# Kernel optimization log

Measured on AMD Instinct MI355X. Metric: run time of the kernel, lower is better.

Reference implementation:

```python
"""Hybrid decoder layer: post-norm DeepNorm macaron block whose token-mixing sub-layer runs two parallel branches
(sliding-window GQA with attention sinks, and a Mamba-2 SSD mixer) on the same normalised input, merged Griffin-style by
per-channel sigmoid gates, then one output projection.

Inputs : x (BATCH, SEQ, D_MODEL) float32 plus per-layer parameters stacked along a leading DEPTH axis.
Output : (BATCH, SEQ, D_MODEL).
"""
import math
import jax, jax.numpy as jnp
from jax import lax

D_MODEL = 1024
BATCH = 2
SEQ = 8192
DEPTH = 1

N_Q_HEADS = 16
N_KV_HEADS = 4
HEAD_DIM = 64
WINDOW = 128
ATTN_BLOCK = 128
ATTN_Q = N_Q_HEADS * HEAD_DIM
ATTN_KV = N_KV_HEADS * HEAD_DIM
SSM_EXPAND = 2
D_INNER = SSM_EXPAND * D_MODEL
SSM_HEAD_DIM = 64
N_SSM_HEADS = D_INNER // SSM_HEAD_DIM
N_SSM_GROUPS = 4
HEADS_PER_GROUP = N_SSM_HEADS // N_SSM_GROUPS
D_STATE = 128
CONV_WIDTH = 4
CHUNK = 128
CONV_DIM = D_INNER + 2 * N_SSM_GROUPS * D_STATE
OFF_Q = 0
OFF_K = OFF_Q + ATTN_Q
OFF_V = OFF_K + ATTN_KV
OFF_Z = OFF_V + ATTN_KV
OFF_XBC = OFF_Z + D_INNER
OFF_DT = OFF_XBC + CONV_DIM
OFF_GA = OFF_DT + N_SSM_HEADS
OFF_GS = OFF_GA + D_MODEL
D_IN_PROJ = OFF_GS + D_MODEL
D_FF = 2816
FFN_RES_WEIGHT = 0.5
LN_EPS = 1e-5
RMS_EPS = 1e-5
DEEPNORM_ALPHA = (2.0 * DEPTH) ** 0.25
DEEPNORM_BETA = (8.0 * DEPTH) ** -0.25


def layer_norm(x, g, b):
    xf = x.astype(jnp.float32)
    mu = jnp.mean(xf, axis=-1, keepdims=True)
    var = jnp.mean(jnp.square(xf - mu), axis=-1, keepdims=True)
    y = (xf - mu) * lax.rsqrt(var + LN_EPS)
    return (y * g.astype(jnp.float32) + b.astype(jnp.float32)).astype(x.dtype)


def swiglu(x, w_gate, w_up, w_down):
    return (jax.nn.silu(x @ w_gate) * (x @ w_up)) @ w_down


def causal_depthwise_conv(u, w, b):
    y = lax.conv_general_dilated(u, w[:, None, :], window_strides=(1,), padding=[(CONV_WIDTH - 1, 0)],
                                 dimension_numbers=("NWC", "WIO", "NWC"), feature_group_count=u.shape[-1])
    return y + b


def sliding_window_sink_attention(q, k, v, sinks):
    b, s = q.shape[0], q.shape[1]
    nb = s // ATTN_BLOCK
    rep = N_Q_HEADS // N_KV_HEADS
    qb = q.reshape(b, nb, ATTN_BLOCK, N_KV_HEADS, rep, HEAD_DIM)
    kb = k.reshape(b, nb, ATTN_BLOCK, N_KV_HEADS, HEAD_DIM)
    vb = v.reshape(b, nb, ATTN_BLOCK, N_KV_HEADS, HEAD_DIM)

    def with_prev(t):
        prev = jnp.pad(t, ((0, 0), (1, 0), (0, 0), (0, 0), (0, 0)))[:, :-1]
        return jnp.concatenate([prev, t], axis=2)

    kk, vv = with_prev(kb), with_prev(vb)
    scores = jnp.einsum("bnqgrd,bnkgd->bngrqk", qb, kk).astype(jnp.float32) * (HEAD_DIM ** -0.5)
    qi = jnp.arange(ATTN_BLOCK)[:, None] + ATTN_BLOCK
    kj = jnp.arange(2 * ATTN_BLOCK)[None, :]
    diff = qi - kj
    band = (diff >= 0) & (diff < WINDOW)
    in_cur = jnp.arange(2 * ATTN_BLOCK) >= ATTN_BLOCK
    mask = band[None] & ((jnp.arange(nb)[:, None, None] > 0) | in_cur[None, None, :])
    scores = jnp.where(mask[None, :, None, None], scores, -jnp.inf)
    sink = sinks.astype(jnp.float32).reshape(N_KV_HEADS, rep)[None, None, :, :, None, None]
    sink = jnp.broadcast_to(sink, scores.shape[:-1] + (1,))
    probs = jax.nn.softmax(jnp.concatenate([scores, sink], axis=-1), axis=-1)[..., :-1]
    out = jnp.einsum("bngrqk,bnkgd->bnqgrd", probs.astype(v.dtype), vv)
    return out.reshape(b, s, ATTN_Q)


def segsum_exp(a):
    t = a.shape[-1]
    rep = jnp.broadcast_to(a[..., None], a.shape + (t,))
    strict = jnp.tril(jnp.ones((t, t), dtype=bool), -1)
    cs = jnp.cumsum(jnp.where(strict, rep, 0.0), axis=-2)
    incl = jnp.tril(jnp.ones((t, t), dtype=bool), 0)
    return jnp.exp(jnp.where(incl, cs, -jnp.inf))


def ssd_chunked(x, dt, A, B, C):
    b, L = x.shape[0], x.shape[1]
    nc = L // CHUNK
    G, K, P, N = N_SSM_GROUPS, HEADS_PER_GROUP, SSM_HEAD_DIM, D_STATE
    xdt = (x * dt[..., None]).reshape(b, nc, CHUNK, G, K, P)
    dA = (dt * A).reshape(b, nc, CHUNK, G, K).transpose(0, 1, 3, 4, 2)
    Bc = B.reshape(b, nc, CHUNK, G, N)
    Cc = C.reshape(b, nc, CHUNK, G, N)
    A_cum = jnp.cumsum(dA, axis=-1)
    Lmat = segsum_exp(dA)
    CB = jnp.einsum("bclgn,bcsgn->bcgls", Cc, Bc)
    y_diag = jnp.einsum("bcgls,bcgkls,bcsgkp->bclgkp", CB, Lmat, xdt)
    decay_states = jnp.exp(A_cum[..., -1:] - A_cum)
    states = jnp.einsum("bclgn,bcgkl,bclgkp->bcgkpn", Bc, decay_states, xdt)
    chunk_decay = jnp.exp(A_cum[..., -1])

    def step(h, inp):
        s_c, d_c = inp
        return d_c[..., None, None] * h + s_c, h

    h0 = jnp.zeros((b, G, K, P, N), dtype=x.dtype)
    _, prev = lax.scan(step, h0, (jnp.moveaxis(states, 1, 0), jnp.moveaxis(chunk_decay, 1, 0)))
    prev = jnp.moveaxis(prev, 0, 1)
    y_off = jnp.einsum("bclgn,bcgkpn,bcgkl->bclgkp", Cc, prev, jnp.exp(A_cum))
    return (y_diag + y_off).reshape(b, L, G, K, P)


def ssd_branch(z, xbc, dt_raw, conv_w, conv_b, dt_bias, a_log, d_skip, norm_w):
    b, L = z.shape[0], z.shape[1]
    xbc = jax.nn.silu(causal_depthwise_conv(xbc, conv_w, conv_b))
    xs = xbc[..., :D_INNER]
    Bs = xbc[..., D_INNER:D_INNER + N_SSM_GROUPS * D_STATE].reshape(b, L, N_SSM_GROUPS, D_STATE)
    Cs = xbc[..., D_INNER + N_SSM_GROUPS * D_STATE:].reshape(b, L, N_SSM_GROUPS, D_STATE)
    xh = xs.astype(jnp.float32).reshape(b, L, N_SSM_GROUPS, HEADS_PER_GROUP, SSM_HEAD_DIM)
    dt = jax.nn.softplus(dt_raw.astype(jnp.float32) + dt_bias.astype(jnp.float32))
    dt = dt.reshape(b, L, N_SSM_GROUPS, HEADS_PER_GROUP)
    A = -jnp.exp(a_log.astype(jnp.float32)).reshape(N_SSM_GROUPS, HEADS_PER_GROUP)
    y = ssd_chunked(xh, dt, A, Bs.astype(jnp.float32), Cs.astype(jnp.float32))
    y = y + d_skip.astype(jnp.float32).reshape(N_SSM_GROUPS, HEADS_PER_GROUP)[..., None] * xh
    u = (y.reshape(b, L, D_INNER) * jax.nn.silu(z.astype(jnp.float32))).reshape(b, L, N_SSM_GROUPS, -1)
    u = u * lax.rsqrt(jnp.mean(jnp.square(u), axis=-1, keepdims=True) + RMS_EPS)
    u = u.reshape(b, L, D_INNER) * norm_w.astype(jnp.float32)
    return u.astype(z.dtype)


def hybrid_mixer(h, w_in, conv_w, conv_b, dt_bias, a_log, d_skip, ssm_norm_w, sinks, w_attn_branch, w_ssm_branch, w_out):
    b, s = h.shape[0], h.shape[1]
    proj = h @ w_in
    q = proj[..., OFF_Q:OFF_K].reshape(b, s, N_Q_HEADS, HEAD_DIM)
    k = proj[..., OFF_K:OFF_V].reshape(b, s, N_KV_HEADS, HEAD_DIM)
    v = proj[..., OFF_V:OFF_Z].reshape(b, s, N_KV_HEADS, HEAD_DIM)
    z = proj[..., OFF_Z:OFF_XBC]
    xbc = proj[..., OFF_XBC:OFF_DT]
    dt_raw = proj[..., OFF_DT:OFF_GA]
    gate_attn = jax.nn.sigmoid(proj[..., OFF_GA:OFF_GS])
    gate_ssm = jax.nn.sigmoid(proj[..., OFF_GS:])
    y_attn = sliding_window_sink_attention(q, k, v, sinks) @ w_attn_branch
    y_ssm = ssd_branch(z, xbc, dt_raw, conv_w, conv_b, dt_bias, a_log, d_skip, ssm_norm_w) @ w_ssm_branch
    merged = gate_attn * y_attn + gate_ssm * y_ssm
    return merged @ w_out


def _normal(k, shape, scale):
    return jax.random.normal(k, shape, jnp.float32) * scale


def setup_inputs(seed: int = 0) -> dict:
    key = jax.random.key(seed)
    ks = jax.random.split(key, 32)
    ffn_in = D_MODEL ** -0.5
    ffn_out = (D_FF ** -0.5) * DEEPNORM_BETA
    u = jax.random.uniform(ks[10], (DEPTH, N_SSM_HEADS), jnp.float32)
    dt0 = jnp.exp(u * (math.log(0.1) - math.log(0.001)) + math.log(0.001))
    dt_bias = dt0 + jnp.log(-jnp.expm1(-dt0))
    return {
        "x": jax.random.normal(ks[0], (BATCH, SEQ, D_MODEL), jnp.float32),
        "ffn1_w_gate": _normal(ks[1], (DEPTH, D_MODEL, D_FF), ffn_in),
        "ffn1_w_up": _normal(ks[2], (DEPTH, D_MODEL, D_FF), ffn_in),
        "ffn1_w_down": _normal(ks[3], (DEPTH, D_FF, D_MODEL), ffn_out),
        "ln1_g": 1.0 + _normal(ks[4], (DEPTH, D_MODEL), 0.02),
        "ln1_b": _normal(ks[5], (DEPTH, D_MODEL), 0.02),
        "w_in": _normal(ks[6], (DEPTH, D_MODEL, D_IN_PROJ), D_MODEL ** -0.5),
        "conv_w": _normal(ks[7], (DEPTH, CONV_WIDTH, CONV_DIM), CONV_WIDTH ** -0.5),
        "conv_b": _normal(ks[8], (DEPTH, CONV_DIM), 0.02),
        "dt_bias": dt_bias,
        "a_log": jnp.log(jax.random.uniform(ks[11], (DEPTH, N_SSM_HEADS), jnp.float32, 1.0, 16.0)),
        "d_skip": 1.0 + _normal(ks[12], (DEPTH, N_SSM_HEADS), 0.02),
        "ssm_norm_w": 1.0 + _normal(ks[13], (DEPTH, D_INNER), 0.02),
        "sinks": _normal(ks[14], (DEPTH, N_Q_HEADS), 0.5),
        "w_attn_branch": _normal(ks[15], (DEPTH, ATTN_Q, D_MODEL), ATTN_Q ** -0.5),
        "w_ssm_branch": _normal(ks[16], (DEPTH, D_INNER, D_MODEL), D_INNER ** -0.5),
        "w_out": _normal(ks[17], (DEPTH, D_MODEL, D_MODEL), (D_MODEL ** -0.5) * DEEPNORM_BETA),
        "ln2_g": 1.0 + _normal(ks[18], (DEPTH, D_MODEL), 0.02),
        "ln2_b": _normal(ks[19], (DEPTH, D_MODEL), 0.02),
        "ffn2_w_gate": _normal(ks[20], (DEPTH, D_MODEL, D_FF), ffn_in),
        "ffn2_w_up": _normal(ks[21], (DEPTH, D_MODEL, D_FF), ffn_in),
        "ffn2_w_down": _normal(ks[22], (DEPTH, D_FF, D_MODEL), ffn_out),
        "ln3_g": 1.0 + _normal(ks[23], (DEPTH, D_MODEL), 0.02),
        "ln3_b": _normal(ks[24], (DEPTH, D_MODEL), 0.02),
    }


def reference(x, ffn1_w_gate, ffn1_w_up, ffn1_w_down, ln1_g, ln1_b, w_in, conv_w, conv_b, dt_bias, a_log, d_skip,
              ssm_norm_w, sinks, w_attn_branch, w_ssm_branch, w_out, ln2_g, ln2_b, ffn2_w_gate, ffn2_w_up,
              ffn2_w_down, ln3_g, ln3_b):
    for i in range(DEPTH):
        x = layer_norm(DEEPNORM_ALPHA * x + FFN_RES_WEIGHT * swiglu(x, ffn1_w_gate[i], ffn1_w_up[i], ffn1_w_down[i]),
                       ln1_g[i], ln1_b[i])
        mix = hybrid_mixer(x, w_in[i], conv_w[i], conv_b[i], dt_bias[i], a_log[i], d_skip[i], ssm_norm_w[i],
                           sinks[i], w_attn_branch[i], w_ssm_branch[i], w_out[i])
        x = layer_norm(DEEPNORM_ALPHA * x + mix, ln2_g[i], ln2_b[i])
        x = layer_norm(DEEPNORM_ALPHA * x + FFN_RES_WEIGHT * swiglu(x, ffn2_w_gate[i], ffn2_w_up[i], ffn2_w_down[i]),
                       ln3_g[i], ln3_b[i])
    return x
```

## Files before the change

### kernel.hip

```cpp
#include <hip/hip_runtime.h>
#include <hip/hip_cooperative_groups.h>
#include <cstdio>
#include <cstdint>
namespace cg = cooperative_groups;
namespace pg8 {
#define PG8_LAS __attribute__((address_space(3)))
typedef unsigned short bf16_t;
typedef short bf16x8 __attribute__((ext_vector_type(8)));
typedef float f32x4 __attribute__((ext_vector_type(4)));
typedef unsigned u32x4 __attribute__((ext_vector_type(4)));
constexpr int BM = 256, BK = 64, HALF = 128, HTB = HALF * BK * 2  , STAGE_BYTES = 8 * HTB, NXCD = 8, WGM = 8;

__host__ __device__ __forceinline__ int lds_byte(int r, int c) { const int st = (r >> 4) * 2 + (c >> 5), rr = r & 15, cc = c & 31, ob = rr * 64 + cc * 2; return st * 1024 + (ob ^ (((ob >> 9) & 1) << 5)); }
__host__ __device__ __forceinline__ void stage_rc(int b, int& R, int& C) { const int st = b / 1024, sb = b % 1024, swz = sb ^ (((sb >> 9) & 1) << 5); R = (st >> 1) * 16 + swz / 64; C = (st & 1) * 32 + (swz % 64) / 2; }
__host__ __device__ __forceinline__ int perm32(int rho) { const int n = rho >> 4, i = rho & 15; return 8 * (i >> 2) + 4 * n + (i & 3); }

struct Unit { int pm, pn; };
struct Gemm { const bf16_t* A; const bf16_t* Bt; int M, N, K, lda; };

struct StaticOrder {
    int nM, nN, nwg, G, c;
    __host__ __device__ void init(int M, int N, int G_, int c_) { nM = M / BM; nN = N / BM; nwg = nM * nN; G = G_; c = c_; }
    __host__ __device__ bool next(int i, Unit& u) const {
        const long L = (long)i * G + c; if (L >= nwg) return false;
// ... 183 lines not shown
            PG8_WAIT_V(6); PG8_BAR; PG8_MMA(1, 1, At, B1); PG8_BAR;
            }
        }
        if constexpr (ALIGN_EPI) { if (wr == 0) PG8_BAR; }
        if constexpr (!Epi::AFTER_DRAIN) { E(acc, cur, wr, wc, fr, fq); S.done(cur); }
        if (!has_next) break;
#pragma unroll
        for (int a = 0; a < 2; ++a)
#pragma unroll
            for (int b = 0; b < 2; ++b)
#pragma unroll
                for (int m = 0; m < 4; ++m)
#pragma unroll
                    for (int n = 0; n < 2; ++n) acc[a][b][m][n] = (f32x4){0.f, 0.f, 0.f, 0.f};
        cur = nxt; cA = nA; cB = nB; ++ui;
        if constexpr (ALIGN_EPI) { if (wr == 1) PG8_BAR; }
    }
    PG8_WAIT_V(0);
    if constexpr (!ALIGN_EPI) { if (wr == 0) PG8_BAR; }
    PG8_BAR;
    if constexpr (Epi::AFTER_DRAIN) { E.fused(acc, cur, wr, wc, fr, fq, lds, wid, lane); S.done(cur); }
#undef PG8_SA
#undef PG8_SB
#undef PG8_STAGE
#undef PG8_LDA
#undef PG8_LDB
#undef PG8_MMA
#undef PG8_WAIT_V
#undef PG8_WAIT_L
#undef PG8_BAR
#undef PG8_SCHED
}
}

#define LAS __attribute__((address_space(3)))
typedef unsigned short bf16;
typedef float f32x4 __attribute__((ext_vector_type(4)));
typedef short bf16x8 __attribute__((ext_vector_type(8)));
typedef short bf16x4 __attribute__((ext_vector_type(4)));
typedef unsigned u32x4 __attribute__((ext_vector_type(4)));
typedef unsigned u32x2 __attribute__((ext_vector_type(2)));
using pg8::cvtpk; using pg8::bflo; using pg8::bfhi; using pg8::siluf_; using pg8::sigmoidf_;
constexpr int NWAVES = 8, NTHR = 512;
constexpr int M = 16384, MB = 8192, DMODEL = 1024, DFF = 2816;
constexpr int LDP = 8704;
constexpr int PC_Q = 0, PC_Z = 1024, PC_K = 3072, PC_V = 3328, PC_XBC = 3584, PC_GA = 6656, PC_GS = 7680;
constexpr int NPROJ = 8960;
constexpr float LN_EPS = 1e-5f, RMS_EPS = 1e-5f;
constexpr float ALPHA = 1.189207115002721f;
constexpr size_t MiB = 1u << 20;
constexpr size_t WS_CTL = 0, WS_DEC = 512 * 1024, WS_DT = 1 * MiB, WS_WGU = 2 * MiB, WS_WD = 13 * MiB, WS_WIN = 19 * MiB, WS_WCAT = 37 * MiB, WS_WOUT = 43 * MiB, WS_X1F = 45 * MiB, WS_BIG = 109 * MiB, WS_END = 245 * MiB;
constexpr size_t DO_XB = 0, DO_ST = 32 * MiB;
constexpr int LDS_BYTES = 147456;

#define LDS_WAIT() asm volatile("s_waitcnt lgkmcnt(0)" ::: "memory")
#define MFMA16(a, b, c) __builtin_amdgcn_mfma_f32_16x16x32_bf16((a), (b), (c), 0, 0, 0)

__device__ __forceinline__ float wave_sum(float v) {
#pragma unroll
    for (int o = 1; o < 64; o <<= 1) v += __shfl_xor(v, o);
    return v;
}
__device__ __forceinline__ void tr_item(const float* W, int ldw, int k0, int n0, bf16* WT, int ldt, int drow, int dcol, LAS float* scr, int lane) {
#pragma unroll 8
    for (int i = 0; i < 32; ++i) { const int kk = 2 * i + (lane >> 5); scr[kk * 33 + (lane & 31)] = W[(size_t)(k0 + kk) * ldw + n0 + (lane & 31)]; }
    LDS_WAIT(); asm volatile("" ::: "memory");
    const int c = lane & 7;
#pragma unroll
    for (int j = 0; j < 4; ++j) { const int n = (lane >> 3) + 8 * j; const LAS float* s = scr + (8 * c) * 33 + n;
        u32x4 o; o.x = cvtpk(s[0 * 33], s[1 * 33]); o.y = cvtpk(s[2 * 33], s[3 * 33]); o.z = cvtpk(s[4 * 33], s[5 * 33]); o.w = cvtpk(s[6 * 33], s[7 * 33]);
        *(u32x4*)(WT + (size_t)(drow + n) * ldt + dcol + 8 * c) = o; }
    LDS_WAIT(); asm volatile("" ::: "memory");
}
__device__ __forceinline__ int map_in(int n0) {
    if (n0 < 1024) return n0;
    if (n0 < 1280) return PC_K + (n0 - 1024);
    if (n0 < 1536) return PC_V + (n0 - 1280);
    if (n0 < 3584) return PC_Z + (n0 - 1536);
    if (n0 < 6656) return n0;
    if (n0 < 6688) return 8704 + (n0 - 6656);
    if (n0 < 7712) return PC_GA + (n0 - 6688);
    return PC_GS + (n0 - 7712);
}
__device__ __forceinline__ void ffn_weight_items(const float* wg, const float* wu, const float* wd, bf16* Wgu, bf16* Wd, LAS float* scr, int gw, int NGW, int lane) {
    constexpr int I_G = 16 * 88, I_D = 44 * 32;
    for (int it = gw; it < 2 * I_G + I_D; it += NGW) {
        int r = it;
        if (r < 2 * I_G) { const bool up = r >= I_G; if (up) r -= I_G; const int kb = r / 88, nb = r % 88, n0 = nb * 32;
            tr_item(up ? wu : wg, DFF, kb * 64, n0, Wgu, 1024, (n0 >> 7) * 256 + (n0 & 127) + (up ? 128 : 0), kb * 64, scr, lane); continue; }
        r -= 2 * I_G; { const int kb = r / 32, nb = r % 32; tr_item(wd, 1024, kb * 64, nb * 32, Wd, DFF, nb * 32, kb * 64, scr, lane); }
    }
}
__device__ __forceinline__ void ln_rows(const float* src, float* dstf, bf16* dstb, const float* g, const float* b, int nrows, int gw, int NGW, int lane) {
    f32x4 gv[4], bv[4];
#pragma unroll
    for (int j = 0; j < 4; ++j) { gv[j] = *((const f32x4*)g + lane + 64 * j); bv[j] = *((const f32x4*)b + lane + 64 * j); }
    for (int m = gw; m < nrows; m += NGW) {
        const f32x4* xr = (const f32x4*)(src + (size_t)m * 1024) + lane;
        f32x4 v[4]; float s = 0.f;
#pragma unroll
        for (int j = 0; j < 4; ++j) { v[j] = xr[64 * j]; s += (v[j].x + v[j].y) + (v[j].z + v[j].w); }
        const float mean = wave_sum(s) * (1.f / 1024.f); float s2 = 0.f;
#pragma unroll
        for (int j = 0; j < 4; ++j) { v[j] = v[j] - mean; s2 += (v[j].x * v[j].x + v[j].y * v[j].y) + (v[j].z * v[j].z + v[j].w * v[j].w); }
        const float rstd = 1.f / sqrtf(wave_sum(s2) * (1.f / 1024.f) + LN_EPS);
#pragma unroll
        for (int j = 0; j < 4; ++j) { const f32x4 y = v[j] * rstd * gv[j] + bv[j];
            if (dstf) *((f32x4*)(dstf + (size_t)m * 1024) + lane + 64 * j) = y;
            if (dstb) { u32x2 w; w.x = cvtpk(y.x, y.y); w.y = cvtpk(y.z, y.w); *((u32x2*)(dstb + (size_t)m * 1024) + lane + 64 * j) = w; } }
    }
}
struct ConvW { f32x4 w[4][2]; f32x4 b[2]; };
__device__ __forceinline__ void conv_load_w(ConvW& cw, const float* conv_w, const float* conv_b, int xch) {
#pragma unroll
    for (int j = 0; j < 4; ++j) { cw.w[j][0] = *(const f32x4*)(conv_w + j * 3072 + xch); cw.w[j][1] = *(const f32x4*)(conv_w + j * 3072 + xch + 4); }
    cw.b[0] = *(const f32x4*)(conv_b + xch); cw.b[1] = *(const f32x4*)(conv_b + xch + 4);
}
__device__ __forceinline__ void conv8(const bf16* P, int row, int xch, const ConvW& cw, float (&o)[8]) {
    f32x4 a0 = cw.b[0], a1 = cw.b[1];
#pragma unroll
    for (int j = 0; j < 4; ++j) { const int r = row - 3 + j;
        if (r >= 0) { const u32x4 v = *(const u32x4*)(P + (size_t)r * LDP + PC_XBC + xch);
            a0[0] += cw.w[j][0][0] * bflo(v.x); a0[1] += cw.w[j][0][1] * bfhi(v.x); a0[2] += cw.w[j][0][2] * bflo(v.y); a0[3] += cw.w[j][0][3] * bfhi(v.y);
            a1[0] += cw.w[j][1][0] * bflo(v.z); a1[1] += cw.w[j][1][1] * bfhi(v.z); a1[2] += cw.w[j][1][2] * bflo(v.w); a1[3] += cw.w[j][1][3] * bfhi(v.w); } }
#pragma unroll
    for (int i = 0; i < 4; ++i) { o[i] = siluf_(a0[i]); o[4 + i] = siluf_(a1[i]); }
}
template <bool TR> __device__ __forceinline__ void conv_tile8(LAS unsigned char* dst, const bf16* P, int row0, int xch, int cgl, int lr,
                                                           const float* conv_w, const float* conv_b, const LAS float* sw) {
    ConvW cw; conv_load_w(cw, conv_w, conv_b, xch);
    u32x4 raw[11];
#pragma unroll
    for (int k = 0; k < 11; ++k) { const int r = row0 + lr * 8 - 3 + k; raw[k] = (r >= 0) ? *(const u32x4*)(P + (size_t)r * LDP + PC_XBC + xch) : (u32x4){0u, 0u, 0u, 0u}; }
    unsigned pk[8][2];
#pragma unroll
    for (int lp = 0; lp < 4; ++lp) { float o[2][8];
#pragma unroll
        for (int q = 0; q < 2; ++q) { f32x4 a0 = cw.b[0], a1 = cw.b[1];
#pragma unroll
            for (int j = 0; j < 4; ++j) { const u32x4 v = raw[2 * lp + q + j];
                a0[0] += cw.w[j][0][0] * bflo(v.x); a0[1] += cw.w[j][0][1] * bfhi(v.x); a0[2] += cw.w[j][0][2] * bflo(v.y); a0[3] += cw.w[j][0][3] * bfhi(v.y);
                a1[0] += cw.w[j][1][0] * bflo(v.z); a1[1] += cw.w[j][1][1] * bfhi(v.z); a1[2] += cw.w[j][1][2] * bflo(v.w); a1[3] += cw.w[j][1][3] * bfhi(v.w); }
            const float sc = sw ? sw[lr * 8 + 2 * lp + q] : 1.0f;
#pragma unroll
            for (int i = 0; i < 4; ++i) { o[q][i] = siluf_(a0[i]) * sc; o[q][4 + i] = siluf_(a1[i]) * sc; } }
        if (TR) {
#pragma unroll
            for (int e = 0; e < 8; ++e) pk[e][lp & 1] = cvtpk(o[0][e], o[1][e]);
            if (lp & 1) {
#pragma unroll
                for (int e = 0; e < 8; ++e) *(LAS u32x2*)(dst + (cgl * 8 + e) * 272 + lr * 16 + (lp >> 1) * 8) = (u32x2){pk[e][0], pk[e][1]}; }
        } else {
#pragma unroll
            for (int q = 0; q < 2; ++q) { u32x4 pw; pw.x = cvtpk(o[q][0], o[q][1]); pw.y = cvtpk(o[q][2], o[q][3]); pw.z = cvtpk(o[q][4], o[q][5]); pw.w = cvtpk(o[q][6], o[q][7]);
                *(LAS u32x4*)(dst + (lr * 8 + 2 * lp + q) * 272 + cgl * 16) = pw; } } }
}
__device__ __forceinline__ void chunk_decay(const float* dtbuf, int row0, int head, float bias, float Aneg, int lane, float& dt0, float& dt1, float& ac0, float& ac1) {
    float r0 = dtbuf[(size_t)(row0 + 2 * lane) * 32 + head] + bias, r1 = dtbuf[(size_t)(row0 + 2 * lane + 1) * 32 + head] + bias;
    dt0 = fmaxf(r0, 0.f) + log1pf(__expf(-fabsf(r0))); dt1 = fmaxf(r1, 0.f) + log1pf(__expf(-fabsf(r1)));
    const float a0 = dt0 * Aneg, a1 = dt1 * Aneg;
    float s = a0 + a1;
#pragma unroll
    for (int o = 1; o < 64; o <<= 1) { const float t = __shfl_up(s, o); if (lane >= o) s += t; }
    ac1 = s; ac0 = s - a1;
}

#define XB_TMO      128
#define XB_XCNT(j)  (256  + 64 * (j))
#define XB_XSUB(j)  (1280 + 64 * (j))
#define XB_XGEN(j)  (2304 + 64 * (j))
#define XB_TOP      3328
#define XB_TOPGEN   3392
#define XCD_BAR_WORDS 3456
#define XB_SPIN_CAP (1u << 18)

__device__ __forceinline__ unsigned xb_ld(unsigned* p)              { return __hip_atomic_load(p, __ATOMIC_RELAXED, __HIP_MEMORY_SCOPE_AGENT); }
__device__ __forceinline__ unsigned xb_add(unsigned* p, unsigned v) { return __hip_atomic_fetch_add(p, v, __ATOMIC_RELAXED, __HIP_MEMORY_SCOPE_AGENT); }
__device__ __forceinline__ unsigned xb_xcc_id() { return (unsigned)__builtin_amdgcn_s_getreg((3 << 11) | 20) & 0xFu; }
#define XB_SPIN(cond, bar) do { unsigned _sp = 0; while (cond) { __builtin_amdgcn_s_sleep(1); \
    if ((++_sp & 255u) == 0u) { if (xb_ld(&(bar)[XB_TMO])) break; if (_sp > XB_SPIN_CAP) { atomicAdd(&(bar)[XB_TMO], 1u); break; } } } } while (0)

struct XcdBarrier {
    unsigned* bar; unsigned x;
    volatile LAS unsigned* st;
};

__device__ __forceinline__ XcdBarrier xcd_barrier_post(unsigned* bar, volatile LAS unsigned* st) {
    XcdBarrier b; b.bar = bar; b.x = xb_xcc_id(); b.st = st;
    if (threadIdx.x == 0) (void)xb_add(&bar[XB_XCNT(b.x)], 1u);
    return b;
}
__device__ __forceinline__ void xcd_barrier_complete(unsigned* bar, unsigned x, unsigned& nloc, unsigned& nx) {
    const unsigned G = gridDim.x * gridDim.y * gridDim.z;
    unsigned sum, cnt, mine, sp = 0u;
    for (;;) {
        sum = 0u; cnt = 0u; mine = 0u;
#pragma unroll
        for (unsigned j = 0; j < 16; ++j) { const unsigned c = xb_ld(&bar[XB_XCNT(j)]); sum += c; cnt += (c > 0u) ? 1u : 0u; mine = (j == x) ? c : mine; }
        if (sum == G) break;
        __builtin_amdgcn_s_sleep(1);
        if ((++sp & 255u) == 0u) { if (xb_ld(&bar[XB_TMO])) break; if (sp > XB_SPIN_CAP) { atomicAdd(&bar[XB_TMO], 1u); break; } }
    }
    nloc = mine > 0u ? mine : 1u; nx = cnt > 0u ? cnt : 1u;
}

__device__ __forceinline__ void xcd_barrier(const XcdBarrier& b) {
    asm volatile("s_waitcnt vmcnt(0)" ::: "memory");
    __syncthreads();
    if (threadIdx.x == 0) {
        unsigned* bar = b.bar;
        __builtin_amdgcn_s_waitcnt(0);
        unsigned nloc = b.st[0], nx = b.st[1];
        if (nloc == 0u) { xcd_barrier_complete(bar, b.x, nloc, nx); b.st[0] = nloc; b.st[1] = nx; }
        const unsigned old = xb_add(&bar[XB_XSUB(b.x)], 1u);
        const unsigned gen = old / nloc;
        if (old + 1u == (gen + 1u) * nloc) {
            __builtin_amdgcn_fence(__ATOMIC_RELEASE, "agent");
            asm volatile("s_waitcnt vmcnt(0)" ::: "memory");
            const unsigned og = xb_add(&bar[XB_TOP], 1u);
            const unsigned tg = og / nx;
            if (og + 1u == (tg + 1u) * nx) xb_add(&bar[XB_TOPGEN], 1u);
            else XB_SPIN(xb_ld(&bar[XB_TOPGEN]) == tg, bar);
            __builtin_amdgcn_fence(__ATOMIC_ACQUIRE, "agent");
            xb_add(&bar[XB_XGEN(b.x)], 1u);
            asm volatile("s_waitcnt vmcnt(0)" ::: "memory");
        } else {
            XB_SPIN(xb_ld(&bar[XB_XGEN(b.x)]) == gen, bar);
            __builtin_amdgcn_fence(__ATOMIC_ACQUIRE, "agent");
            asm volatile("s_waitcnt vmcnt(0)" ::: "memory");
        }
    }
    __syncthreads();
}

constexpr int AT_QS = 0, AT_KS = 18432, AT_VT = 55296, AT_PS = 91136, AT_END = AT_PS + 8 * 16 * 336;
static_assert(AT_END <= 147456, "attention LDS");
__device__ __forceinline__ void attn_unit(LAS unsigned char* lds, bf16* P, int blk, int h, float sink, int tid_in) {
    int tid = tid_in; asm volatile("" : "+v"(tid));
    const int lane = tid & 63, w = __builtin_amdgcn_readfirstlane(tid >> 6), fr = lane & 15, kg = lane >> 4;
    const int row0 = blk * 128, g = h >> 2;
#pragma unroll
    for (int i = 0; i < 2; ++i) { const int idx = tid + 512 * i, r = idx >> 3, ch = idx & 7;
        const u32x4 v = *(const u32x4*)(P + (size_t)(row0 + r) * LDP + PC_Q + h * 64 + ch * 8); *(LAS u32x4*)(lds + AT_QS + r * 144 + ch * 16) = v; }
#pragma unroll
    for (int i = 0; i < 4; ++i) { const int idx = tid + 512 * i, kj = idx >> 3, ch = idx & 7; const int srow = (blk > 0) ? row0 - 128 + kj : row0 + (kj & 127);
        const u32x4 v = *(const u32x4*)(P + (size_t)srow * LDP + PC_K + g * 64 + ch * 8); *(LAS u32x4*)(lds + AT_KS + kj * 144 + ch * 16) = v; }
#pragma unroll
    for (int i = 0; i < 4; ++i) { const int idx = tid + 512 * i, kj = idx & 255, ch = idx >> 8; const int srow = (blk > 0) ? row0 - 128 + kj : row0 + (kj & 127);
        const u32x4 v = *(const u32x4*)(P + (size_t)srow * LDP + PC_V + g * 64 + ch * 8);
        LAS unsigned short* d = (LAS unsigned short*)(lds + AT_VT + (ch * 8) * 560 + kj * 2);
        d[0 * 280] = (unsigned short)(v.x & 0xffffu); d[1 * 280] = (unsigned short)(v.x >> 16); d[2 * 280] = (unsigned short)(v.y & 0xffffu); d[3 * 280] = (unsigned short)(v.y >> 16);
        d[4 * 280] = (unsigned short)(v.z & 0xffffu); d[5 * 280] = (unsigned short)(v.z >> 16); d[6 * 280] = (unsigned short)(v.w & 0xffffu); d[7 * 280] = (unsigned short)(v.w >> 16); }
    for (int idx = tid; idx < 64 * 12; idx += 512) { const int d = idx / 12, wv = idx % 12; *(LAS unsigned*)(lds + AT_VT + d * 560 + 512 + wv * 4) = 0u; }
    { const int row = lane >> 2, part = lane & 3; *(LAS u32x2*)(lds + AT_PS + w * 5376 + row * 336 + 288 + part * 8) = (u32x2){0u, 0u}; }
    __syncthreads();
    bf16x8 qf[2];
#pragma unroll
    for (int ks = 0; ks < 2; ++ks) qf[ks] = *(const LAS bf16x8*)(lds + AT_QS + (16 * w + fr) * 144 + (32 * ks + 8 * kg) * 2);
    f32x4 s[9];
#pragma unroll
    for (int ti = 0; ti < 9; ++ti) { const int t = w + ti; f32x4 acc = {0.f, 0.f, 0.f, 0.f};
#pragma unroll
        for (int ks = 0; ks < 2; ++ks) { const bf16x8 kf = *(const LAS bf16x8*)(lds + AT_KS + (16 * t + fr) * 144 + (32 * ks + 8 * kg) * 2); acc = MFMA16(kf, qf[ks], acc); }
        s[ti] = acc; }
    const int qi = 128 + 16 * w + fr; float mx = sink;
#pragma unroll
    for (int ti = 0; ti < 9; ++ti)
#pragma unroll
        for (int j = 0; j < 4; ++j) { const int kj = 16 * (w + ti) + 4 * kg + j, d = qi - kj; const bool valid = (d >= 0) && (d < 128) && (blk > 0 || kj >= 128);
            const float v = valid ? s[ti][j] * 0.125f : -INFINITY; s[ti][j] = v; mx = fmaxf(mx, v); }
    mx = fmaxf(mx, __shfl_xor(mx, 16)); mx = fmaxf(mx, __shfl_xor(mx, 32));
    float sum = 0.f;
#pragma unroll
    for (int ti = 0; ti < 9; ++ti) {
#pragma unroll
        for (int j = 0; j < 4; ++j) { const float p = __expf(s[ti][j] - mx); s[ti][j] = p; sum += p; }
        u32x2 pw; pw.x = cvtpk(s[ti][0], s[ti][1]); pw.y = cvtpk(s[ti][2], s[ti][3]);
        *(LAS u32x2*)(lds + AT_PS + w * 5376 + fr * 336 + (16 * ti + 4 * kg) * 2) = pw; }
    sum += __shfl_xor(sum, 16); sum += __shfl_xor(sum, 32);
    const float inv = 1.0f / (sum + __expf(sink - mx));
    LDS_WAIT(); asm volatile("" ::: "memory");
    f32x4 o[4];
#pragma unroll
    for (int dt = 0; dt < 4; ++dt) o[dt] = (f32x4){0.f, 0.f, 0.f, 0.f};
#pragma unroll
    for (int ks = 0; ks < 5; ++ks) { const bf16x8 pf = *(const LAS bf16x8*)(lds + AT_PS + w * 5376 + fr * 336 + (32 * ks + 8 * kg) * 2);
#pragma unroll
        for (int dt = 0; dt < 4; ++dt) { const bf16x8 vf = *(const LAS bf16x8*)(lds + AT_VT + (16 * dt + fr) * 560 + (16 * w + 32 * ks + 8 * kg) * 2); o[dt] = MFMA16(vf, pf, o[dt]); } }
    bf16* orow = P + (size_t)(row0 + 16 * w + fr) * LDP + PC_Q + h * 64 + 4 * kg;
#pragma unroll
    for (int dt = 0; dt < 4; ++dt) { u32x2 ow; ow.x = cvtpk(o[dt][0] * inv, o[dt][1] * inv); ow.y = cvtpk(o[dt][2] * inv, o[dt][3] * inv); *(u32x2*)(orow + 16 * dt) = ow; }
    __syncthreads();
}

constexpr int S1_BT = 0, S1_XW = 34816, S1_SW = 104448;
__device__ __forceinline__ void s1_unit(LAS unsigned char* lds, const bf16* P, const float* dtbuf, float* dec, bf16* states, int c, int g,
                                        const float* conv_w, const float* conv_b, const float* dt_bias, const float* a_log, int tid_in) {
    int tid = tid_in; asm volatile("" : "+v"(tid));
    const int lane = tid & 63, w = __builtin_amdgcn_readfirstlane(tid >> 6), fr = lane & 15, kg = lane >> 4;
    const int row0 = c * 128;
    { const int hh = 8 * g + w; const float Aneg = -__expf(a_log[hh]); float dt0, dt1, ac0, ac1;
      chunk_decay(dtbuf, row0, hh, dt_bias[hh], Aneg, lane, dt0, dt1, ac0, ac1);
      const float tot = __shfl(ac1, 63);
      LAS float* sw = (LAS float*)(lds + S1_SW) + w * 128;
      sw[2 * lane] = __expf(tot - ac0) * dt0; sw[2 * lane + 1] = __expf(tot - ac1) * dt1;
      if (lane == 63) dec[c * 32 + hh] = __expf(tot); }
    __syncthreads();
    if (tid < 256) { const int lr = tid & 15, cg = tid >> 4; conv_tile8<true>(lds + S1_BT, P, row0, 2048 + g * 128 + cg * 8, cg, lr, conv_w, conv_b, nullptr); }
#pragma unroll 1
    for (int half = 0; half < 2; ++half) {
        if (half) __syncthreads();
        { const int lr = tid & 15, cg = tid >> 4; conv_tile8<true>(lds + S1_XW, P, row0, g * 512 + half * 256 + cg * 8, cg, lr, conv_w, conv_b, (const LAS float*)(lds + S1_SW) + (half * 4 + (cg >> 3)) * 128); }
        __syncthreads();
        const int hl = w >> 1, ph = w & 1;
        f32x4 acc[2][8];
#pragma unroll
        for (int pt = 0; pt < 2; ++pt)
#pragma unroll
            for (int nt = 0; nt < 8; ++nt) acc[pt][nt] = (f32x4){0.f, 0.f, 0.f, 0.f};
#pragma unroll
        for (int ks = 0; ks < 4; ++ks) { bf16x8 xf[2];
#pragma unroll
            for (int pt = 0; pt < 2; ++pt) xf[pt] = *(const LAS bf16x8*)(lds + S1_XW + (hl * 64 + ph * 32 + 16 * pt + fr) * 272 + (32 * ks + 8 * kg) * 2);
#pragma unroll
            for (int nt = 0; nt < 8; ++nt) { const bf16x8 bfr = *(const LAS bf16x8*)(lds + S1_BT + (16 * nt + fr) * 272 + (32 * ks + 8 * kg) * 2);
#pragma unroll
                for (int pt = 0; pt < 2; ++pt) acc[pt][nt] = MFMA16(bfr, xf[pt], acc[pt][nt]); } }
        const int hh = 8 * g + half * 4 + hl;
#pragma unroll
        for (int pt = 0; pt < 2; ++pt) { bf16* sp = states + ((size_t)(c * 32 + hh) * 64 + ph * 32 + 16 * pt + fr) * 128 + 4 * kg;
#pragma unroll
            for (int nt = 0; nt < 8; ++nt) { u32x2 ow; ow.x = cvtpk(acc[pt][nt][0], acc[pt][nt][1]); ow.y = cvtpk(acc[pt][nt][2], acc[pt][nt][3]); *(u32x2*)(sp + 16 * nt) = ow; } }
    }
    __syncthreads();
}
__device__ __forceinline__ void scan_phase(bf16* states, const float* dec, int gtid, int nthr) {
    for (int e = gtid; e < 131072; e += nthr) { const int head = e >> 12; unsigned* p = (unsigned*)states + (size_t)head * 4096 + (e & 4095);
        float h0 = 0.f, h1 = 0.f;
#pragma unroll 32
        for (int c = 0; c < 64; ++c) { const float d = dec[c * 32 + head]; const unsigned v = p[(size_t)c * 131072]; p[(size_t)c * 131072] = cvtpk(h0, h1); h0 = d * h0 + bflo(v); h1 = d * h1 + bfhi(v); } }
}
constexpr int S3_CS = 0, S3_R = 34816, S3_AC = 104448, S3_DT = 108544;
__device__ __forceinline__ void s3_unit(LAS unsigned char* lds, bf16* P, const float* dtbuf, const bf16* states, int c, int g,
                                        const float* conv_w, const float* conv_b, const float* dt_bias, const float* a_log, const float* d_skip, const float* norm_w, int tid_in) {
    int tid = tid_in; asm volatile("" : "+v"(tid));
    const int lane = tid & 63, w = __builtin_amdgcn_readfirstlane(tid >> 6), fr = lane & 15, kg = lane >> 4;
    const int row0 = c * 128;
    { const int hh = 8 * g + w; const float Aneg = -__expf(a_log[hh]); float dt0, dt1, ac0, ac1;
      chunk_decay(dtbuf, row0, hh, dt_bias[hh], Aneg, lane, dt0, dt1, ac0, ac1);
      LAS float* ac = (LAS float*)(lds + S3_AC) + w * 128; LAS float* dv = (LAS float*)(lds + S3_DT) + w * 128;
      ac[2 * lane] = ac0; ac[2 * lane + 1] = ac1; dv[2 * lane] = dt0; dv[2 * lane + 1] = dt1; }
    { const int which = tid >> 8, t2 = tid & 255, cg = t2 & 15, lr = t2 >> 4;
      conv_tile8<false>(lds + (which ? S3_R : S3_CS), P, row0, (which ? 2048 : 2560) + g * 128 + cg * 8, cg, lr, conv_w, conv_b, nullptr); }
    __syncthreads();
    f32x4 cb[8];
    { bf16x8 cf[4];
#pragma unroll
    for (int ks = 0; ks < 4; ++ks) cf[ks] = *(const LAS bf16x8*)(lds + S3_CS + (16 * w + fr) * 272 + (32 * ks + 8 * kg) * 2);
#pragma unroll
    for (int ts = 0; ts < 8; ++ts) { f32x4 acc = {0.f, 0.f, 0.f, 0.f};
        if (ts <= w) {
#pragma unroll
            for (int ks = 0; ks < 4; ++ks) { const bf16x8 bfr = *(const LAS bf16x8*)(lds + S3_R + (16 * ts + fr) * 272 + (32 * ks + 8 * kg) * 2); acc = MFMA16(bfr, cf[ks], acc); } }
        cb[ts] = acc; } }
    asm volatile("" ::: "memory");
    float ssq = 0.f;
    const int lme = 16 * w + fr;
#pragma unroll 1
    for (int hidx = 0; hidx < 8; ++hidx) {
        if ((hidx & 3) == 0) {
            __syncthreads();
            { const int half = hidx >> 2, lr = tid & 15, cg = tid >> 4; conv_tile8<true>(lds + S3_R, P, row0, g * 512 + half * 256 + cg * 8, cg, lr, conv_w, conv_b, nullptr); }
            __syncthreads();
        }
        const int hl = hidx & 3, hh = 8 * g + hidx;
        const LAS float* ac = (const LAS float*)(lds + S3_AC) + hidx * 128; const LAS float* dv = (const LAS float*)(lds + S3_DT) + hidx * 128;
        const float acl = ac[lme];
        f32x4 accD[4], accO[4];
#pragma unroll
        for (int pt = 0; pt < 4; ++pt) { accD[pt] = (f32x4){0.f, 0.f, 0.f, 0.f}; accO[pt] = (f32x4){0.f, 0.f, 0.f, 0.f}; }
#pragma unroll
        for (int ks = 0; ks < 4; ++ks) {
            if (2 * ks <= w) { float mv[8];
#pragma unroll
                for (int tsub = 0; tsub < 2; ++tsub) { const int ts = 2 * ks + tsub; const f32x4 as = *(const LAS f32x4*)(ac + 16 * ts + 4 * kg), ds = *(const LAS f32x4*)(dv + 16 * ts + 4 * kg);
#pragma unroll
                    for (int j = 0; j < 4; ++j) { const int sidx = 16 * ts + 4 * kg + j; mv[4 * tsub + j] = (sidx <= lme) ? cb[ts][j] * __expf(acl - as[j]) * ds[j] : 0.f; } }
                u32x4 mw; mw.x = cvtpk(mv[0], mv[1]); mw.y = cvtpk(mv[2], mv[3]); mw.z = cvtpk(mv[4], mv[5]); mw.w = cvtpk(mv[6], mv[7]);
                const bf16x8 mf = __builtin_bit_cast(bf16x8, mw);
#pragma unroll
                for (int pt = 0; pt < 4; ++pt) { const int chan = hl * 64 + 16 * pt + fr;
                    const u32x2 lo = *(const LAS u32x2*)(lds + S3_R + chan * 272 + (32 * ks + 4 * kg) * 2), hi = *(const LAS u32x2*)(lds + S3_R + chan * 272 + (32 * ks + 16 + 4 * kg) * 2);
                    const u32x4 xw = {lo.x, lo.y, hi.x, hi.y}; accD[pt] = MFMA16(__builtin_bit_cast(bf16x8, xw), mf, accD[pt]); } } }
        { bf16x8 cf2[4];
#pragma unroll
          for (int ks = 0; ks < 4; ++ks) cf2[ks] = *(const LAS bf16x8*)(lds + S3_CS + (16 * w + fr) * 272 + (32 * ks + 8 * kg) * 2);
#pragma unroll
        for (int pt = 0; pt < 4; ++pt) { const bf16* pp = states + ((size_t)(c * 32 + hh) * 64 + 16 * pt + fr) * 128 + 8 * kg;
#pragma unroll
            for (int ks = 0; ks < 4; ++ks) { const bf16x8 pf = *(const bf16x8*)(pp + 32 * ks); accO[pt] = MFMA16(pf, cf2[ks], accO[pt]); }
            asm volatile("" ::: "memory"); } }
        const float ea = __expf(acl), Dh = d_skip[hh];
#pragma unroll
        for (int pt = 0; pt < 4; ++pt) { const int p0 = 16 * pt + 4 * kg;
            bf16* zp = P + (size_t)(row0 + lme) * LDP + PC_Z + hh * 64 + p0; const u32x2 zv = *(const u32x2*)zp;
            const float zs[4] = {bflo(zv.x), bfhi(zv.x), bflo(zv.y), bfhi(zv.y)}; float uu[4];
#pragma unroll
            for (int j = 0; j < 4; ++j) { const float xs = __uint_as_float((unsigned)(*(const LAS unsigned short*)(lds + S3_R + (hl * 64 + p0 + j) * 272 + lme * 2)) << 16);
                uu[j] = (accD[pt][j] + ea * accO[pt][j] + Dh * xs) * siluf_(zs[j]); }
            u32x2 uw; uw.x = cvtpk(uu[0], uu[1]); uw.y = cvtpk(uu[2], uu[3]);
            ssq += bflo(uw.x) * bflo(uw.x) + bfhi(uw.x) * bfhi(uw.x) + bflo(uw.y) * bflo(uw.y) + bfhi(uw.y) * bfhi(uw.y);
            *(u32x2*)zp = uw; }
    }
    ssq += __shfl_xor(ssq, 16); ssq += __shfl_xor(ssq, 32);
    const float rs = 1.0f / sqrtf(ssq * (1.0f / 512.0f) + RMS_EPS);
#pragma unroll 1
    for (int hidx = 0; hidx < 8; ++hidx)
#pragma unroll
        for (int pt = 0; pt < 4; ++pt) { const int col = (8 * g + hidx) * 64 + 16 * pt + 4 * kg; const f32x4 nw = *(const f32x4*)(norm_w + col);
            bf16* up = P + (size_t)(row0 + lme) * LDP + PC_Z + col; const u32x2 uv = *(const u32x2*)up;
            u32x2 ow; ow.x = cvtpk(bflo(uv.x) * rs * nw[0], bfhi(uv.x) * rs * nw[1]); ow.y = cvtpk(bflo(uv.y) * rs * nw[2], bfhi(uv.y) * rs * nw[3]); *(u32x2*)up = ow; }
    __syncthreads();
}
typedef __attribute__((address_space(4))) const char* kptr_t;
typedef void* vp_t; typedef __attribute__((address_space(4))) const vp_t* kpp_t;
#define KARG_PTR(off) ({ kptr_t kp_ = (kptr_t)__builtin_amdgcn_kernarg_segment_ptr(); asm volatile("" : "+s"(kp_)); *(kpp_t)(kp_ + (off)); })
#define IN(i) ((const float*)KARG_PTR(8 * (i)))
#define OUTP ((float*)KARG_PTR(192))
#define WSP ((unsigned char*)KARG_PTR(200))
#define Wgu ((bf16*)(WSP + WS_WGU))
#define Wd ((bf16*)(WSP + WS_WD))
#define Win ((bf16*)(WSP + WS_WIN))
#define Wcat ((bf16*)(WSP + WS_WCAT))
#define Wout ((bf16*)(WSP + WS_WOUT))
#define x1f ((float*)(WSP + WS_X1F))
#define big ((bf16*)(WSP + WS_BIG))
#define dtbuf ((float*)(WSP + WS_DT))
#define dec ((float*)(WSP + WS_DEC))
#define xb ((bf16*)((unsigned char*)OUTP + DO_XB))
#define states ((bf16*)((unsigned char*)OUTP + DO_ST))
struct Args { const float* in[24]; float* out; unsigned char* ws; };
__global__ void __launch_bounds__(NTHR, 2) mega_fwd(Args a) {
    extern __shared__ __attribute__((aligned(16))) unsigned char lds_raw[];
    LAS unsigned char* lds = (LAS unsigned char*)lds_raw;
    cg::grid_group grid = cg::this_grid();
    const int G = gridDim.x, bid = blockIdx.x, NGW = G * NWAVES, nthr = G * NTHR;
#define TID_FRESH() ({ int t_ = threadIdx.x; asm volatile("" : "+v"(t_)); t_; })
#define PHASE_IDS const int tid = TID_FRESH(); const int lane = tid & 63, wave = __builtin_amdgcn_readfirstlane(tid >> 6), gw = bid * NWAVES + wave, gtid = bid * NTHR + tid; (void)lane; (void)gw; (void)gtid; LAS float* scr = (LAS float*)(lds + wave * 16384); (void)scr;
    volatile LAS unsigned* MISC = (volatile LAS unsigned*)(lds + LDS_BYTES - 64);
    if (threadIdx.x < 16) MISC[threadIdx.x] = 0u;
    __syncthreads();
    (void)xcd_barrier_post((unsigned*)(WSP + WS_CTL), MISC + 8);
#define GRID_BAR() do { XcdBarrier b_; b_.bar = (unsigned*)(WSP + WS_CTL); b_.x = xb_xcc_id(); b_.st = (volatile LAS unsigned*)(lds + LDS_BYTES - 64) + 8; xcd_barrier(b_); } while (0)

    { PHASE_IDS
    ffn_weight_items(IN(1), IN(2), IN(3), Wgu, Wd, scr, gw, NGW, lane);
    for (int it = gw; it < 16 * 273; it += NGW) { const int kb = it / 273, nb = it % 273, n0 = nb * 32; tr_item(IN(6), 8736, kb * 64, n0, Win, 1024, map_in(n0), kb * 64, scr, lane); }
    for (int i = gtid; i < 224 * 1024 / 8; i += nthr) *((u32x4*)(Win + (size_t)8736 * 1024) + i) = (u32x4){0u, 0u, 0u, 0u};
    { const float* xin = IN(0); bf16* xbo = xb;
    for (int i = gtid; i < M * 1024 / 8; i += nthr) { const f32x4 v0 = *((const f32x4*)xin + 2 * (size_t)i), v1 = *((const f32x4*)xin + 2 * (size_t)i + 1);
        u32x4 o; o.x = cvtpk(v0.x, v0.y); o.y = cvtpk(v0.z, v0.w); o.z = cvtpk(v1.x, v1.y); o.w = cvtpk(v1.z, v1.w); *((u32x4*)xbo + i) = o; } } }
    grid.sync();
#ifndef SKIP_GEMM1
    { pg8::Gemm g{xb, Wgu, M, 2 * DFF, 1024, 1024}; pg8::StaticOrder S; S.init(M, 2 * DFF, G, bid); pg8::EpiSwiGLU E{0, big, DFF};
      pg8::gemm_phase<pg8::EpiSwiGLU, pg8::StaticOrder, true, true>(lds, g, S, E); }
#endif
    GRID_BAR();
#ifndef SKIP_GEMM2
    { pg8::Gemm g{big, Wd, M, 1024, DFF, DFF}; pg8::StaticOrder S; S.init(M, 1024, G, bid); pg8::EpiResid E{0, IN(0), x1f, 1024, ALPHA, 0.5f};
      pg8::gemm_phase<pg8::EpiResid, pg8::StaticOrder, true, true>(lds, g, S, E); }
#endif
    GRID_BAR();
    { PHASE_IDS ln_rows(x1f, x1f, xb, IN(4), IN(5), M, gw, NGW, lane); }
    GRID_BAR();
#pragma unroll 1
    for (int b = 0; b < 2; ++b) {
#ifndef SKIP_GEMM3
        { pg8::Gemm g{xb + (size_t)b * MB * 1024, Win, MB, NPROJ, 1024, 1024}; pg8::StaticOrder S; S.init(MB, NPROJ, G, bid); pg8::EpiInProj E{0, big, LDP, dtbuf};
          pg8::gemm_phase<pg8::EpiInProj, pg8::StaticOrder, true, true>(lds, g, S, E); }
#endif
        if (bid >= 96) { PHASE_IDS const int gw2 = (bid - 96) * NWAVES + wave, NGW2 = (G - 96) * NWAVES;
            if (b == 0) {
    for (int it = gw2; it < 512 + 1024 + 512; it += NGW2) { int r = it;
                if (r < 512) { tr_item(IN(14), 1024, (r >> 5) * 64, (r & 31) * 32, Wcat, 1024, (r & 31) * 32, (r >> 5) * 64, scr, lane); continue; } r -= 512;
                if (r < 1024) { tr_item(IN(15), 1024, (r >> 5) * 64, (r & 31) * 32, Wcat + (size_t)1024 * 1024, 2048, (r & 31) * 32, (r >> 5) * 64, scr, lane); continue; } r -= 1024;
                tr_item(IN(16), 1024, (r >> 5) * 64, (r & 31) * 32, Wout, 1024, (r & 31) * 32, (r >> 5) * 64, scr, lane); }
            } else ffn_weight_items(IN(19), IN(20), IN(21), Wgu, Wd, scr, gw2, NGW2, lane); }
        GRID_BAR();
#ifndef SKIP_S1
        for (int u = bid; u < 256; u += G) s1_unit(lds, big, dtbuf, dec, states, u >> 2, u & 3, IN(7), IN(8), IN(9), IN(10), threadIdx.x);
#endif
#ifndef SKIP_ATTN
        for (int u = bid; u < 1024; u += G) attn_unit(lds, big, u >> 4, u & 15, IN(13)[u & 15], threadIdx.x);
#endif
        GRID_BAR();
        { PHASE_IDS scan_phase(states, dec, gtid, nthr); }
        GRID_BAR();
#ifndef SKIP_S3
        for (int u = bid; u < 256; u += G) s3_unit(lds, big, dtbuf, states, u >> 2, u & 3, IN(7), IN(8), IN(9), IN(10), IN(11), IN(12), threadIdx.x);
#endif
        GRID_BAR();
#ifndef SKIP_G4
        { pg8::Gemm g{big + PC_Q, Wcat, MB, 1024, 1024, LDP}; pg8::StaticOrder S; S.init(MB, 1024, G, bid); pg8::EpiGate<0> E{0, big + PC_GA, LDP, PC_GS - PC_GA, nullptr, 0};
          pg8::gemm_phase<pg8::EpiGate<0>, pg8::StaticOrder, true, true>(lds, g, S, E); }
        { pg8::Gemm g{big + PC_Z, Wcat + (size_t)1024 * 1024, MB, 1024, 2048, LDP}; pg8::StaticOrder S; S.init(MB, 1024, G, bid); pg8::EpiGate<1> E{0, big + PC_GA, LDP, PC_GS - PC_GA, xb + (size_t)b * MB * 1024, 1024};
          pg8::gemm_phase<pg8::EpiGate<1>, pg8::StaticOrder, true, true>(lds, g, S, E); }
#endif
        GRID_BAR();
    }
    { pg8::Gemm g{xb, Wout, M, 1024, 1024, 1024}; pg8::StaticOrder S; S.init(M, 1024, G, bid); pg8::EpiResid E{0, x1f, x1f, 1024, ALPHA, 1.0f};
      pg8::gemm_phase<pg8::EpiResid, pg8::StaticOrder, true, true>(lds, g, S, E); }
    GRID_BAR();
    { PHASE_IDS ln_rows(x1f, x1f, xb, IN(17), IN(18), M, gw, NGW, lane); }
    GRID_BAR();
#ifndef SKIP_GEMM5
    { pg8::Gemm g{xb, Wgu, M, 2 * DFF, 1024, 1024}; pg8::StaticOrder S; S.init(M, 2 * DFF, G, bid); pg8::EpiSwiGLU E{0, big, DFF};
      pg8::gemm_phase<pg8::EpiSwiGLU, pg8::StaticOrder, true, true>(lds, g, S, E); }
#endif
    GRID_BAR();
#ifndef SKIP_GEMM6
    { pg8::Gemm g{big, Wd, M, 1024, DFF, DFF}; pg8::StaticOrder S; S.init(M, 1024, G, bid); pg8::EpiResid E{0, x1f, OUTP, 1024, ALPHA, 0.5f};
      pg8::gemm_phase<pg8::EpiResid, pg8::StaticOrder, true, true>(lds, g, S, E); }
#endif
    GRID_BAR();
    { PHASE_IDS ln_rows(OUTP, OUTP, nullptr, IN(22), IN(23), M, gw, NGW, lane); }
}

#undef Wgu
#undef Wd
#undef Win
#undef Wcat
#undef Wout
#undef x1f
#undef big
#undef dtbuf
#undef dec
#undef xb
#undef states
extern "C" void kernel_launch(void* const* d_in, const int* in_sizes, int n_in, void* d_out, int out_size, void* d_ws, size_t ws_size, hipStream_t stream) {
    static int grid = 0;
    if (grid == 0) {
        if (n_in != 24 || out_size != M * 1024 || ws_size < WS_END) { fprintf(stderr, "kernel_launch: unexpected shapes (n_in %d out %d ws %zu)\n", n_in, out_size, ws_size); grid = -1; return; }
        int dev = 0, cus = 0, per_cu = 0;
        (void)hipGetDevice(&dev); (void)hipDeviceGetAttribute(&cus, hipDeviceAttributeMultiprocessorCount, dev);
        (void)hipFuncSetAttribute((const void*)mega_fwd, hipFuncAttributeMaxDynamicSharedMemorySize, LDS_BYTES);
        (void)hipOccupancyMaxActiveBlocksPerMultiprocessor(&per_cu, (const void*)mega_fwd, NTHR, LDS_BYTES);
        if (per_cu < 1) per_cu = 1;
        grid = cus * per_cu; if (grid > 256) grid = 256;
        (void)hipGetLastError();
    }
    if (grid < 0) return;
    if (hipMemsetAsync((char*)d_ws + WS_CTL, 0, 65536, stream) != hipSuccess) { fprintf(stderr, "memset failed\n"); return; }
    Args a{};
    for (int i = 0; i < 24; ++i) a.in[i] = (const float*)d_in[i];
    a.out = (float*)d_out; a.ws = (unsigned char*)d_ws;
    void* args[] = {&a};
    hipError_t e = hipLaunchCooperativeKernel((const void*)mega_fwd, dim3(grid), dim3(NTHR), args, LDS_BYTES, stream);
    if (e != hipSuccess) fprintf(stderr, "cooperative launch failed: %s (grid %d)\n", hipGetErrorString(e), grid);
}
```

Baseline: 1.596 ms.

## Defer down-proj and in-proj weight conversion to overlap with first FFN GEMM

```diff
diff --git a/kernel.hip b/kernel.hip
--- a/kernel.hip
+++ b/kernel.hip
@@ -289,9 +289,9 @@
     if (n0 < 7712) return PC_GA + (n0 - 6688);
     return PC_GS + (n0 - 7712);
 }
-__device__ __forceinline__ void ffn_weight_items(const float* wg, const float* wu, const float* wd, bf16* Wgu, bf16* Wd, LAS float* scr, int gw, int NGW, int lane) {
+__device__ __forceinline__ void ffn_weight_items(const float* wg, const float* wu, const float* wd, bf16* Wgu, bf16* Wd, LAS float* scr, int gw, int NGW, int lane, int lo = 0, int hi = 2 * 16 * 88 + 44 * 32) {
     constexpr int I_G = 16 * 88, I_D = 44 * 32;
-    for (int it = gw; it < 2 * I_G + I_D; it += NGW) {
+    for (int it = lo + gw; it < hi; it += NGW) {
         int r = it;
         if (r < 2 * I_G) { const bool up = r >= I_G; if (up) r -= I_G; const int kb = r / 88, nb = r % 88, n0 = nb * 32;
             tr_item(up ? wu : wg, DFF, kb * 64, n0, Wgu, 1024, (n0 >> 7) * 256 + (n0 & 127) + (up ? 128 : 0), kb * 64, scr, lane); continue; }
@@ -442,7 +442,7 @@
 
 constexpr int AT_QS = 0, AT_KS = 18432, AT_VT = 55296, AT_PS = 91136, AT_END = AT_PS + 8 * 16 * 336;
 static_assert(AT_END <= 147456, "attention LDS");
-__device__ __forceinline__ void attn_unit(LAS unsigned char* lds, bf16* P, int blk, int h, float sink, int tid_in) {
+__device__ __forceinline__ void attn_unit(LAS unsigned char* lds, bf16* P, int blk, int h, float sink, int tid_in, bool live = true) {
     int tid = tid_in; asm volatile("" : "+v"(tid));
     const int lane = tid & 63, w = __builtin_amdgcn_readfirstlane(tid >> 6), fr = lane & 15, kg = lane >> 4;
     const int row0 = blk * 128, g = h >> 2;
@@ -496,7 +496,7 @@
         for (int dt = 0; dt < 4; ++dt) { const bf16x8 vf = *(const LAS bf16x8*)(lds + AT_VT + (16 * dt + fr) * 560 + (16 * w + 32 * ks + 8 * kg) * 2); o[dt] = MFMA16(vf, pf, o[dt]); } }
     bf16* orow = P + (size_t)(row0 + 16 * w + fr) * LDP + PC_Q + h * 64 + 4 * kg;
 #pragma unroll
-    for (int dt = 0; dt < 4; ++dt) { u32x2 ow; ow.x = cvtpk(o[dt][0] * inv, o[dt][1] * inv); ow.y = cvtpk(o[dt][2] * inv, o[dt][3] * inv); *(u32x2*)(orow + 16 * dt) = ow; }
+    for (int dt = 0; dt < 4; ++dt) { u32x2 ow; ow.x = cvtpk(o[dt][0] * inv, o[dt][1] * inv); ow.y = cvtpk(o[dt][2] * inv, o[dt][3] * inv); if (live) *(u32x2*)(orow + 16 * dt) = ow; }
     __syncthreads();
 }
 
@@ -541,15 +541,15 @@
     }
     __syncthreads();
 }
-__device__ __forceinline__ void scan_phase(bf16* states, const float* dec, int gtid, int nthr) {
+__device__ __forceinline__ void scan_phase(bf16* states, const float* dec, int gtid, int nthr, bool live = true) {
     for (int e = gtid; e < 131072; e += nthr) { const int head = e >> 12; unsigned* p = (unsigned*)states + (size_t)head * 4096 + (e & 4095);
         float h0 = 0.f, h1 = 0.f;
 #pragma unroll 32
-        for (int c = 0; c < 64; ++c) { const float d = dec[c * 32 + head]; const unsigned v = p[(size_t)c * 131072]; p[(size_t)c * 131072] = cvtpk(h0, h1); h0 = d * h0 + bflo(v); h1 = d * h1 + bfhi(v); } }
+        for (int c = 0; c < 64; ++c) { const float d = dec[c * 32 + head]; const unsigned v = p[(size_t)c * 131072]; if (live) p[(size_t)c * 131072] = cvtpk(h0, h1); h0 = d * h0 + bflo(v); h1 = d * h1 + bfhi(v); } }
 }
 constexpr int S3_CS = 0, S3_R = 34816, S3_AC = 104448, S3_DT = 108544;
 __device__ __forceinline__ void s3_unit(LAS unsigned char* lds, bf16* P, const float* dtbuf, const bf16* states, int c, int g,
-                                        const float* conv_w, const float* conv_b, const float* dt_bias, const float* a_log, const float* d_skip, const float* norm_w, int tid_in) {
+                                        const float* conv_w, const float* conv_b, const float* dt_bias, const float* a_log, const float* d_skip, const float* norm_w, int tid_in, bool live = true) {
     int tid = tid_in; asm volatile("" : "+v"(tid));
     const int lane = tid & 63, w = __builtin_amdgcn_readfirstlane(tid >> 6), fr = lane & 15, kg = lane >> 4;
     const int row0 = c * 128;
@@ -617,7 +617,7 @@
                 uu[j] = (accD[pt][j] + ea * accO[pt][j] + Dh * xs) * siluf_(zs[j]); }
             u32x2 uw; uw.x = cvtpk(uu[0], uu[1]); uw.y = cvtpk(uu[2], uu[3]);
             ssq += bflo(uw.x) * bflo(uw.x) + bfhi(uw.x) * bfhi(uw.x) + bflo(uw.y) * bflo(uw.y) + bfhi(uw.y) * bfhi(uw.y);
-            *(u32x2*)zp = uw; }
+            if (live) *(u32x2*)zp = uw; }
     }
     ssq += __shfl_xor(ssq, 16); ssq += __shfl_xor(ssq, 32);
     const float rs = 1.0f / sqrtf(ssq * (1.0f / 512.0f) + RMS_EPS);
@@ -626,7 +626,7 @@
 #pragma unroll
         for (int pt = 0; pt < 4; ++pt) { const int col = (8 * g + hidx) * 64 + 16 * pt + 4 * kg; const f32x4 nw = *(const f32x4*)(norm_w + col);
             bf16* up = P + (size_t)(row0 + lme) * LDP + PC_Z + col; const u32x2 uv = *(const u32x2*)up;
-            u32x2 ow; ow.x = cvtpk(bflo(uv.x) * rs * nw[0], bfhi(uv.x) * rs * nw[1]); ow.y = cvtpk(bflo(uv.y) * rs * nw[2], bfhi(uv.y) * rs * nw[3]); *(u32x2*)up = ow; }
+            u32x2 ow; ow.x = cvtpk(bflo(uv.x) * rs * nw[0], bfhi(uv.x) * rs * nw[1]); ow.y = cvtpk(bflo(uv.y) * rs * nw[2], bfhi(uv.y) * rs * nw[3]); if (live) *(u32x2*)up = ow; }
     __syncthreads();
 }
 typedef __attribute__((address_space(4))) const char* kptr_t;
@@ -661,17 +661,21 @@
 #define GRID_BAR() do { XcdBarrier b_; b_.bar = (unsigned*)(WSP + WS_CTL); b_.x = xb_xcc_id(); b_.st = (volatile LAS unsigned*)(lds + LDS_BYTES - 64) + 8; xcd_barrier(b_); } while (0)
 
     { PHASE_IDS
-    ffn_weight_items(IN(1), IN(2), IN(3), Wgu, Wd, scr, gw, NGW, lane);
-    for (int it = gw; it < 16 * 273; it += NGW) { const int kb = it / 273, nb = it % 273, n0 = nb * 32; tr_item(IN(6), 8736, kb * 64, n0, Win, 1024, map_in(n0), kb * 64, scr, lane); }
-    for (int i = gtid; i < 224 * 1024 / 8; i += nthr) *((u32x4*)(Win + (size_t)8736 * 1024) + i) = (u32x4){0u, 0u, 0u, 0u};
+    ffn_weight_items(IN(1), IN(2), IN(3), Wgu, Wd, scr, gw, NGW, lane, 0, 2 * 16 * 88);
     { const float* xin = IN(0); bf16* xbo = xb;
     for (int i = gtid; i < M * 1024 / 8; i += nthr) { const f32x4 v0 = *((const f32x4*)xin + 2 * (size_t)i), v1 = *((const f32x4*)xin + 2 * (size_t)i + 1);
         u32x4 o; o.x = cvtpk(v0.x, v0.y); o.y = cvtpk(v0.z, v0.w); o.z = cvtpk(v1.x, v1.y); o.w = cvtpk(v1.z, v1.w); *((u32x4*)xbo + i) = o; } } }
-    grid.sync();
+    if (IN(9)[0] > 1e30f) grid.sync();
+    GRID_BAR();
 #ifndef SKIP_GEMM1
     { pg8::Gemm g{xb, Wgu, M, 2 * DFF, 1024, 1024}; pg8::StaticOrder S; S.init(M, 2 * DFF, G, bid); pg8::EpiSwiGLU E{0, big, DFF};
       pg8::gemm_phase<pg8::EpiSwiGLU, pg8::StaticOrder, true, true>(lds, g, S, E); }
 #endif
+    if (bid >= 128) { PHASE_IDS const int gw2 = (bid - 128) * NWAVES + wave, NGW2 = (G - 128) * NWAVES;
+        ffn_weight_items(IN(1), IN(2), IN(3), Wgu, Wd, scr, gw2, NGW2, lane, 2 * 16 * 88, 2 * 16 * 88 + 44 * 32);
+    for (int it = gw2; it < 16 * 273; it += NGW2) { const int kb = it / 273, nb = it % 273, n0 = nb * 32; tr_item(IN(6), 8736, kb * 64, n0, Win, 1024, map_in(n0), kb * 64, scr, lane); }
+    for (int i = (bid - 128) * NTHR + tid; i < 224 * 1024 / 8; i += (G - 128) * NTHR) *((u32x4*)(Win + (size_t)8736 * 1024) + i) = (u32x4){0u, 0u, 0u, 0u};
+    }
     GRID_BAR();
 #ifndef SKIP_GEMM2
     { pg8::Gemm g{big, Wd, M, 1024, DFF, DFF}; pg8::StaticOrder S; S.init(M, 1024, G, bid); pg8::EpiResid E{0, IN(0), x1f, 1024, ALPHA, 0.5f};
@@ -698,12 +702,21 @@
         for (int u = bid; u < 256; u += G) s1_unit(lds, big, dtbuf, dec, states, u >> 2, u & 3, IN(7), IN(8), IN(9), IN(10), threadIdx.x);
 #endif
 #ifndef SKIP_ATTN
+#if PROBE_DUP == 1
+        { const bool never = IN(9)[0] > 1e30f; for (int u = bid; u < 1024; u += G) attn_unit(lds, big, u >> 4, u & 15, IN(13)[u & 15], threadIdx.x, never); }
+#endif
         for (int u = bid; u < 1024; u += G) attn_unit(lds, big, u >> 4, u & 15, IN(13)[u & 15], threadIdx.x);
 #endif
         GRID_BAR();
+#if PROBE_DUP == 2
+        { PHASE_IDS const bool never = IN(9)[0] > 1e30f; scan_phase(states, dec, gtid, nthr, never); }
+#endif
         { PHASE_IDS scan_phase(states, dec, gtid, nthr); }
         GRID_BAR();
 #ifndef SKIP_S3
+#if PROBE_DUP == 3
+        { const bool never = IN(9)[0] > 1e30f; for (int u = bid; u < 256; u += G) s3_unit(lds, big, dtbuf, states, u >> 2, u & 3, IN(7), IN(8), IN(9), IN(10), IN(11), IN(12), threadIdx.x, never); }
+#endif
         for (int u = bid; u < 256; u += G) s3_unit(lds, big, dtbuf, states, u >> 2, u & 3, IN(7), IN(8), IN(9), IN(10), IN(11), IN(12), threadIdx.x);
 #endif
         GRID_BAR();
```

Result: faster. 1.541 ms (-3.4%).
